# Performance work log

Hardware: AMD Instinct MI355X
Metric: run time of the kernel (lower is better)

Reference implementation:

```python
import math
import jax, jax.numpy as jnp
from jax import lax
import numpy as np

D_MODEL = 1024
BATCH = 32
SEQ = 256
DEPTH = 2
DEC_BATCH = 4
DEC_SEQ = 1024
PAST_LEN = 512

GRID_W = 64
QUERY_BLOCK = 128
ROPE_THETA = 10000.0
EPS = 1e-6
DIFF_HEADS = 4
DIFF_QK = 32
DIFF_V = 64
GQA_HEADS = 4
GQA_KV_HEADS = 2
GQA_HEAD_DIM = 64
SSM_WIDTH = 256
SSM_GROUP = 16
SSM_GROUPS = SSM_WIDTH // SSM_GROUP
SSM_STATE = 64
MLA_HEADS = 4
MLA_Q_RANK = 192
MLA_KV_RANK = 128
MLA_NOPE = 64
MLA_ROPE = 32
MLA_V = 64
MIX_WIDTH = DIFF_HEADS * DIFF_V + GQA_HEADS * GQA_HEAD_DIM + SSM_WIDTH + MLA_HEADS * MLA_V
IN_SIZES = (DIFF_HEADS * 2 * DIFF_QK, DIFF_HEADS * 2 * DIFF_QK, DIFF_HEADS * DIFF_V,
            GQA_HEADS * GQA_HEAD_DIM, GQA_KV_HEADS * GQA_HEAD_DIM, GQA_KV_HEADS * GQA_HEAD_DIM,
            SSM_WIDTH, MLA_Q_RANK, MLA_KV_RANK, MLA_ROPE)
IN_COLS = sum(IN_SIZES)
D_FF = 4 * D_MODEL
N_MOD = 6


F32 = jnp.float32


def rmsnorm(x, g):
    xf = x.astype(F32)
    y = xf * lax.rsqrt(jnp.mean(xf * xf, axis=-1, keepdims=True) + EPS)
    return (y * g.astype(F32)).astype(x.dtype)


def rope_angles(t, rot_dim):
    rows = t // GRID_W
    row = jnp.repeat(jnp.arange(rows), GRID_W).astype(F32)
    col = jnp.tile(jnp.arange(GRID_W), rows).astype(F32)
    n = rot_dim // 4
    freq = ROPE_THETA ** (-jnp.arange(n, dtype=F32) / n)
    return row[:, None] * freq, col[:, None] * freq


def apply_rope2d(x, ang_row, ang_col):
    shape = (x.shape[1],) + (1,) * (x.ndim - 3) + (ang_row.shape[-1],)
    half = x.shape[-1] // 2
    xf = x.astype(F32)

    def rot(part, ang):
        cos = jnp.cos(ang).reshape(shape)
        sin = jnp.sin(ang).reshape(shape)
        x1, x2 = jnp.split(part, 2, axis=-1)
        return jnp.concatenate([x1 * cos - x2 * sin, x1 * sin + x2 * cos], axis=-1)

    out = jnp.concatenate([rot(xf[..., :half], ang_row), rot(xf[..., half:], ang_col)], axis=-1)
    return out.astype(x.dtype)


def attend(q, k, v, scale):
    b, tq, hq, dk = q.shape
    hkv = k.shape[2]
    g = hq // hkv
    dv = v.shape[-1]
    qb = min(QUERY_BLOCK, tq)
    nb = tq // qb
    qs = (q.astype(F32) * scale).reshape(b, nb, qb, hkv, g, dk).transpose(1, 0, 2, 3, 4, 5)
    kf = k.astype(F32)
    vf = v.astype(F32)

    def block(qblk):
        s = jnp.einsum('bqhgd,bkhd->bhgqk', qblk, kf)
        p = jax.nn.softmax(s, axis=-1)
        return jnp.einsum('bhgqk,bkhd->bqhgd', p, vf)

    o = lax.map(block, qs)
    return o.transpose(1, 0, 2, 3, 4, 5).reshape(b, tq, hq, dv)


def diff_attention(q, k, v, p, lam_init):
    lam = (jnp.exp(jnp.sum(p['diff_lq1'].astype(F32) * p['diff_lk1'].astype(F32)))
           - jnp.exp(jnp.sum(p['diff_lq2'].astype(F32) * p['diff_lk2'].astype(F32))) + lam_init)
    scale = DIFF_QK ** -0.5
    o1 = attend(q[..., 0, :], k[..., 0, :], v, scale)
    o2 = attend(q[..., 1, :], k[..., 1, :], v, scale)
    o = rmsnorm(o1 - lam * o2, p['diff_subln_g']) * (1.0 - lam_init)
    return o.reshape(o.shape[0], o.shape[1], -1)


def mla_expand(ckv_n, k_rope, w_ukv):
    b, t, _ = ckv_n.shape
    kv = (ckv_n @ w_ukv).reshape(b, t, MLA_HEADS, MLA_NOPE + MLA_V)
    k_nope, v = kv[..., :MLA_NOPE], kv[..., MLA_NOPE:]
    k_r = jnp.broadcast_to(k_rope[:, :, None, :], (b, t, MLA_HEADS, MLA_ROPE)).astype(k_nope.dtype)
    return jnp.concatenate([k_nope, k_r], axis=-1), v


def _linrec(e1, e2):
    a1, b1 = e1
    a2, b2 = e2
    return a1 * a2, a2 * b1 + b2


def ssm_scan(u, a_re, a_im, log_dt, b_re, b_im, c_re, c_im, h0):
    lam = lax.complex(a_re.astype(F32), a_im.astype(F32))
    dt = jnp.exp(log_dt.astype(F32))[:, None]
    a_bar = jnp.exp(lam * dt)
    b_bar = ((a_bar - 1.0) / lam)[..., None] * lax.complex(b_re.astype(F32), b_im.astype(F32))
    c_mat = lax.complex(c_re.astype(F32), c_im.astype(F32))
    bu = jnp.einsum('gpc,btgc->btgp', b_bar, u.astype(jnp.complex64))
    bu = bu.at[:, 0].add(a_bar * h0)
    a_seq = jnp.broadcast_to(a_bar, bu.shape)
    _, h = lax.associative_scan(_linrec, (a_seq, bu), axis=1)
    y = jnp.einsum('gcp,btgp->btgc', c_mat, h).real
    return y, h[:, -1]


def ssm_mixer(u, h0_re, h0_im, p):
    b, t, _ = u.shape
    uf = u.astype(F32).reshape(b, t, SSM_GROUPS, SSM_GROUP)
    h0 = lax.complex(h0_re.astype(F32), h0_im.astype(F32))
    ys, finals = [], []
    for d in range(2):
        ud = uf if d == 0 else jnp.flip(uf, axis=1)
        y, h_last = ssm_scan(ud, p['ssm_a_re'][d], p['ssm_a_im'][d], p['ssm_log_dt'][d],
                             p['ssm_b_re'][d], p['ssm_b_im'][d], p['ssm_c_re'][d], p['ssm_c_im'][d],
                             h0[:, d])
        ys.append(y if d == 0 else jnp.flip(y, axis=1))
        finals.append(h_last)
    y = ys[0] + ys[1] + uf * p['ssm_d'].astype(F32).reshape(SSM_GROUPS, SSM_GROUP)
    g = jax.nn.gelu(y.reshape(b, t, SSM_WIDTH))
    z = g @ p['ssm_w_glu'].astype(F32)
    out = z[..., :SSM_WIDTH] * jax.nn.sigmoid(z[..., SSM_WIDTH:])
    h_fin = jnp.stack(finals, axis=1)
    return out, h_fin.real, h_fin.imag


def token_mixers(h, p, lam_init, ctx, angs):
    b, t, _ = h.shape
    idx = np.cumsum(IN_SIZES)[:-1].tolist()
    dq, dk, dv, gq, gk, gv, u, cq, ckv, kr = jnp.split(h @ p['w_in'], idx, axis=-1)
    dq = dq.reshape(b, t, DIFF_HEADS, 2, DIFF_QK)
    dk = dk.reshape(b, t, DIFF_HEADS, 2, DIFF_QK)
    dv = dv.reshape(b, t, DIFF_HEADS, DIFF_V)
    gq = rmsnorm(gq.reshape(b, t, GQA_HEADS, GQA_HEAD_DIM), p['gqa_qn_g'])
    gk = rmsnorm(gk.reshape(b, t, GQA_KV_HEADS, GQA_HEAD_DIM), p['gqa_kn_g'])
    gv = gv.reshape(b, t, GQA_KV_HEADS, GQA_HEAD_DIM)
    ckv_n = rmsnorm(ckv, p['mla_kvn_g'])
    mq = (rmsnorm(cq, p['mla_qn_g']) @ p['mla_w_uq']).reshape(b, t, MLA_HEADS, MLA_NOPE + MLA_ROPE)
    own = (dk.reshape(b, t, DIFF_HEADS, 2 * DIFF_QK), dv, gk, gv, ckv_n, kr)
    if angs is not None:
        a_diff, a_gqa, a_mla = angs
        dq = apply_rope2d(dq, *a_diff)
        dk = apply_rope2d(dk, *a_diff)
        gq = apply_rope2d(gq, *a_gqa)
        gk = apply_rope2d(gk, *a_gqa)
        mq = jnp.concatenate([mq[..., :MLA_NOPE], apply_rope2d(mq[..., MLA_NOPE:], *a_mla)], axis=-1)
        kr = apply_rope2d(kr, *a_mla)
    mk, mv = mla_expand(ckv_n, kr, p['mla_w_ukv'])
    if ctx is None:
        h0_re = jnp.zeros((b, 2, SSM_GROUPS, SSM_STATE), F32)
        h0_im = jnp.zeros((b, 2, SSM_GROUPS, SSM_STATE), F32)
    else:
        c_dk, c_dv, c_gk, c_gv, c_ckv, c_kr, h0_re, h0_im = ctx
        dk = jnp.concatenate([c_dk.reshape(b, -1, DIFF_HEADS, 2, DIFF_QK), dk], axis=1)
        dv = jnp.concatenate([c_dv, dv], axis=1)
        gk = jnp.concatenate([c_gk, gk], axis=1)
        gv = jnp.concatenate([c_gv, gv], axis=1)
        c_mk, c_mv = mla_expand(c_ckv, c_kr, p['mla_w_ukv'])
        mk = jnp.concatenate([c_mk, mk], axis=1)
        mv = jnp.concatenate([c_mv, mv], axis=1)
    o_diff = diff_attention(dq, dk, dv, p, lam_init)
    o_gqa = attend(gq, gk, gv, GQA_HEAD_DIM ** -0.5).reshape(b, t, -1)
    o_ssm, hT_re, hT_im = ssm_mixer(u, h0_re, h0_im, p)
    o_mla = attend(mq, mk, mv, (MLA_NOPE + MLA_ROPE) ** -0.5).reshape(b, t, -1)
    mixed = jnp.concatenate([o_diff, o_gqa, o_ssm, o_mla], axis=-1).astype(h.dtype)
    return mixed @ p['w_out'], own + (hT_re, hT_im)


def sq_relu_mlp(h, p):
    a = jax.nn.relu(h @ p['mlp_w1'])
    return (a * a) @ p['mlp_w2']


def adaln(cond, p):
    return jax.nn.silu(cond.astype(F32)) @ p['w_ada'] + p['b_ada']


def layer(x, mod, p, lam_init, ctx, angs):
    sh1, sc1, g1, sh2, sc2, g2 = jnp.split(mod.astype(x.dtype), N_MOD, axis=-1)
    h = rmsnorm(x, p['norm1_g']) * (1.0 + sc1) + sh1
    mix, st = token_mixers(h, p, lam_init, ctx, angs)
    x = x + g1 * mix
    h = rmsnorm(x, p['norm2_g']) * (1.0 + sc2) + sh2
    x = x + g2 * sq_relu_mlp(h, p)
    return x, st


def setup_inputs(seed: int = 0) -> dict:
    key = jax.random.key(seed)
    ks = iter(jax.random.split(key, 64))
    L, G, P, C = DEPTH, SSM_GROUPS, SSM_STATE, SSM_GROUP

    def nrm(shape, scale=1.0):
        return jax.random.normal(next(ks), shape, F32) * scale

    def gain(shape):
        return 1.0 + nrm(shape, 0.02)

    return {
        'x_prompt': nrm((BATCH, SEQ, D_MODEL)),
        'x_sample': nrm((DEC_BATCH, DEC_SEQ, D_MODEL)),
        'cache_diff_k': nrm((DEC_BATCH, L, PAST_LEN, DIFF_HEADS, 2 * DIFF_QK)),
        'cache_diff_v': nrm((DEC_BATCH, L, PAST_LEN, DIFF_HEADS, DIFF_V)),
        'cache_gqa_k': nrm((DEC_BATCH, L, PAST_LEN, GQA_KV_HEADS, GQA_HEAD_DIM)),
        'cache_gqa_v': nrm((DEC_BATCH, L, PAST_LEN, GQA_KV_HEADS, GQA_HEAD_DIM)),
        'cache_mla_ckv': nrm((DEC_BATCH, L, PAST_LEN, MLA_KV_RANK)),
        'cache_mla_krope': nrm((DEC_BATCH, L, PAST_LEN, MLA_ROPE)),
        'state_ssm_re': nrm((DEC_BATCH, L, 2, G, P), 0.3),
        'state_ssm_im': nrm((DEC_BATCH, L, 2, G, P), 0.3),
        'c': nrm((DEC_BATCH, D_MODEL)),
        'c_ctx': nrm((D_MODEL,)),
        'norm1_g': gain((L, D_MODEL)),
        'norm2_g': gain((L, D_MODEL)),
        'w_ada': nrm((L, D_MODEL, N_MOD * D_MODEL), 0.5 * D_MODEL ** -0.5),
        'b_ada': nrm((L, N_MOD * D_MODEL), 0.02),
        'w_in': nrm((L, D_MODEL, IN_COLS), D_MODEL ** -0.5),
        'w_out': nrm((L, MIX_WIDTH, D_MODEL), MIX_WIDTH ** -0.5),
# ... rest of the reference not shown
```

## Files before the change

### kernel.hip

```cpp
#include <hip/hip_runtime.h>
#include <hip/hip_cooperative_groups.h>
#include <cstdio>
namespace cg = cooperative_groups;

#ifndef MEGA
#define MEGA 1
#endif

#define DI __device__ __forceinline__
typedef unsigned short u16;
typedef __attribute__((ext_vector_type(8))) short bf16x8;
typedef __attribute__((ext_vector_type(4))) short bf16x4;
typedef __attribute__((ext_vector_type(2))) __bf16 bf2_t;
typedef __attribute__((ext_vector_type(2))) float f32x2;
typedef __attribute__((ext_vector_type(4))) float f32x4;
typedef __attribute__((ext_vector_type(16))) float f32x16;
typedef __attribute__((ext_vector_type(4))) unsigned u32x4;
typedef __attribute__((ext_vector_type(2))) unsigned u32x2;

#define MFMA32(a, b, c) __builtin_amdgcn_mfma_f32_32x32x16_bf16((a), (b), (c), 0, 0, 0)
#define MFMA16(a, b, c) __builtin_amdgcn_mfma_f32_16x16x32_bf16((a), (b), (c), 0, 0, 0)

constexpr int NT = 12288;
constexpr int NCTX = 8192;
// ... 19 lines not shown
constexpr size_t al256(size_t x) { return (x + 255) & ~(size_t)255; }
constexpr size_t OFF_MOD = 0;
constexpr size_t OFF_CTR = al256(OFF_MOD + 2 * 5 * 6144 * 4);
constexpr size_t OFF_BAR = al256(OFF_CTR + 256);
constexpr size_t OFF_ROPE = al256(OFF_BAR + 3456 * 4);
constexpr size_t OFF_ABAR = al256(OFF_ROPE + 2 * 64 * 16 * 8);
constexpr size_t OFF_ATAB = al256(OFF_ABAR + 64 * 64 * 8);
constexpr size_t OFF_CTAB = al256(OFF_ATAB + 64 * 128 * 16 * 2);
constexpr size_t OFF_WIN = al256(OFF_CTAB + 64 * 16 * 128 * 2);
constexpr size_t OFF_WOUT = al256(OFF_WIN + (size_t)2 * 1920 * 1024 * 2);
constexpr size_t OFF_W1 = al256(OFF_WOUT + (size_t)2 * 1024 * 1024 * 2);
constexpr size_t OFF_W2 = al256(OFF_W1 + (size_t)2 * 4096 * 1024 * 2);
constexpr size_t OFF_WUQ = al256(OFF_W2 + (size_t)2 * 4096 * 1024 * 2);
constexpr size_t OFF_WUKV = al256(OFF_WUQ + (size_t)2 * 384 * 192 * 2);
constexpr size_t OFF_WGLU = al256(OFF_WUKV + (size_t)2 * 512 * 128 * 2);
constexpr size_t OFF_H = al256(OFF_WGLU + (size_t)2 * 512 * 256 * 2);
constexpr size_t OFF_MIXED = OFF_H;
constexpr size_t OFF_BIG = al256(OFF_H + (size_t)NT * 1024 * 2);
constexpr size_t OFF_PROJ = OFF_BIG;
constexpr size_t OFF_DQ = al256(OFF_PROJ + (size_t)NT * NP * 4);
constexpr size_t OFF_DKB = al256(OFF_DQ + (size_t)NT * 256 * 2);
constexpr size_t OFF_DVT = al256(OFF_DKB + (size_t)NKR * 256 * 2);
constexpr size_t OFF_GQ = al256(OFF_DVT + (size_t)NKR * 256 * 2);
constexpr size_t OFF_GKB = al256(OFF_GQ + (size_t)NT * 256 * 2);
constexpr size_t OFF_GVT = al256(OFF_GKB + (size_t)NKR * 128 * 2);
constexpr size_t OFF_MQ = al256(OFF_GVT + (size_t)NKR * 128 * 2);
constexpr size_t OFF_MKB = al256(OFF_MQ + (size_t)NT * 384 * 2);
constexpr size_t OFF_MVT = al256(OFF_MKB + (size_t)NKR * 384 * 2);
constexpr size_t OFF_CQN = al256(OFF_MVT + (size_t)NKR * 256 * 2);
constexpr size_t OFF_CKVN = al256(OFF_CQN + (size_t)NT * 192 * 2);
constexpr size_t OFF_YBUF = al256(OFF_CKVN + (size_t)NKR * 128 * 2);
constexpr size_t OFF_END1 = al256(OFF_YBUF + (size_t)2 * NT * 256 * 4);
constexpr size_t OFF_A = OFF_BIG;
constexpr size_t OFF_END2 = al256(OFF_A + (size_t)NT * 4096 * 2);
constexpr size_t WS_NEED = OFF_END1 > OFF_END2 ? OFF_END1 : OFF_END2;
static_assert(WS_NEED <= (size_t)256 * 1024 * 1024, "workspace over 256 MiB");

constexpr int NTHR = 512;
constexpr int NWV = NTHR / 64;
constexpr int LDS_BYTES = 8 * 32 * 132 * 4;

struct P {
  const float* in[N_IN];
  float* out;
  char* ws;
};

DI unsigned pack2(float a, float b) { f32x2 v = {a, b}; return __builtin_bit_cast(unsigned, __builtin_convertvector(v, bf2_t)); }
DI u16 f2bf(float a) { return (u16)(pack2(a, 0.f) & 0xffffu); }
DI bf16x8 pack8(f32x4 a, f32x4 b) {
  u32x4 r = {pack2(a[0], a[1]), pack2(a[2], a[3]), pack2(b[0], b[1]), pack2(b[2], b[3])};
  return __builtin_bit_cast(bf16x8, r);
}
DI u32x2 pack4(f32x4 a) { u32x2 r = {pack2(a[0], a[1]), pack2(a[2], a[3])}; return r; }
DI int get_tid() { int t = threadIdx.x; asm volatile("" : "+v"(t)); return t; }
DI float fexp2(float x) { return __builtin_amdgcn_exp2f(x); }
DI float frcp(float x) { return __builtin_amdgcn_rcpf(x); }
DI float fsigmoid(float w) { return frcp(1.f + fexp2(-w * LOG2E)); }
DI float gelu_tanh(float x) { return x * fsigmoid(1.5957691216057308f * (x + 0.044715f * x * x * x)); }
DI float wave_sum(float v) {
#pragma unroll
  for (int o = 32; o >= 1; o >>= 1) v += __shfl_xor(v, o);
  return v;
}
DI void wave_lds_fence() {
  asm volatile("s_waitcnt lgkmcnt(0)" ::: "memory");
  __builtin_amdgcn_wave_barrier();
}
DI int fetch_item(int* ctr, int lane) {
  int v = 0;
  if (lane == 0) v = atomicAdd(ctr, 1);
  return __builtin_amdgcn_readfirstlane(v);
}
DI size_t vt_off(int b_all, int head, int H) {
  if (b_all < 32) return ((size_t)(b_all * H + head) * 64) * 256;
  return (size_t)32 * H * 64 * 256 + ((size_t)((b_all - 32) * H + head) * 64) * 1536;
}
DI int mod_index(int row) { return row < NCTX ? 0 : 1 + ((row - NCTX) >> 10); }

DI void prologue(const P& p, char* smem) {
  const int tid = get_tid();
  float* fs = (float*)smem;
  constexpr int N_ADA = 384, N_TAB = 64, N_MISC = 1, N_TR = 5700;
  constexpr int TOTAL = N_ADA + N_TAB + N_MISC;
  for (int it = blockIdx.x; it < TOTAL; it += gridDim.x) {
    if (it < N_ADA) {
      const int l = it / 192, ch = it % 192;
      float* sc = fs;
      float* red = fs + 5 * 1024;
      for (int i = tid; i < 5 * 1024; i += NTHR) {
        int m = i >> 10, k = i & 1023;
        float c = (m == 0) ? p.in[I_CCTX][k] : p.in[I_C][(m - 1) * 1024 + k];
        sc[i] = c * fsigmoid(c);
      }
      __syncthreads();
      const int col = tid & 31, kg = tid >> 5;
      const float* w = p.in[I_WADA] + ((size_t)l * 1024 + kg * 64) * 6144 + ch * 32 + col;
      float a0 = 0, a1 = 0, a2 = 0, a3 = 0, a4 = 0;
#pragma unroll 16
      for (int k = 0; k < 64; ++k) {
        float wv = w[(size_t)k * 6144];
        int kk = kg * 64 + k;
        a0 += sc[kk] * wv; a1 += sc[1024 + kk] * wv; a2 += sc[2048 + kk] * wv; a3 += sc[3072 + kk] * wv; a4 += sc[4096 + kk] * wv;
      }
      red[(kg * 5 + 0) * 32 + col] = a0; red[(kg * 5 + 1) * 32 + col] = a1; red[(kg * 5 + 2) * 32 + col] = a2;
      red[(kg * 5 + 3) * 32 + col] = a3; red[(kg * 5 + 4) * 32 + col] = a4;
// ... 210 lines not shown
  __syncthreads();
  const int nk = cur.nk;
  for (int kt = 0; kt < nk; ++kt) {
    const bool early = wave < 4;
    if (early) {
      if (kt + 1 < nk) stage_td(cur, kt + 1, smem + (buf ^ 1) * 65536, tid);
      else if (has_next) stage_td(nxt, 0, smem + (buf ^ 1) * 65536, tid);
    }
    const char* as = smem + buf * 65536 + arow;
    const char* bs = smem + buf * 65536 + 32768 + brow;
#pragma unroll
    for (int ks = 0; ks < 4; ++ks) {
      const int co = (ks == 0) ? c0 : (ks == 1) ? c1 : (ks == 2) ? c2 : c3;
      bf16x8 fa[4], fb[2];
#pragma unroll
      for (int bi = 0; bi < 4; ++bi) fa[bi] = *(const bf16x8*)(as + bi * 4096 + co);
#pragma unroll
      for (int bj = 0; bj < 2; ++bj) fb[bj] = *(const bf16x8*)(bs + bj * 4096 + co);
      __builtin_amdgcn_s_setprio(1);
#pragma unroll
      for (int bi = 0; bi < 4; ++bi)
#pragma unroll
        for (int bj = 0; bj < 2; ++bj) acc[bi][bj] = MFMA32(fa[bi], fb[bj], acc[bi][bj]);
      __builtin_amdgcn_s_setprio(0);
      if (ks == 1 && !early) {
        if (kt + 1 < nk) stage_td(cur, kt + 1, smem + (buf ^ 1) * 65536, tid);
        else if (has_next) stage_td(nxt, 0, smem + (buf ^ 1) * 65536, tid);
      }
    }
    buf ^= 1;
    if (kt + 1 < nk) {
      asm volatile("s_waitcnt vmcnt(0)" ::: "memory");
      __syncthreads();
    }
  }
}

#if MEGA
#define XCD_ID()   ((int)((volatile int*)(smem + LDS_BYTES))[3])
#define XCD_RANK() ((int)((volatile int*)(smem + LDS_BYTES))[2])
#else
#define XCD_ID()   ((int)(blockIdx.x & 7))
#define XCD_RANK() ((int)(blockIdx.x >> 3))
#endif
#define EPI_IDX                                                                                        \
  const int tid = get_tid(), lane = tid & 63, wave = tid >> 6, wm = wave >> 2, wn = wave & 3, l32 = lane & 31, hh = lane >> 5; \
  (void)tid; (void)lane; (void)wave; (void)wm; (void)wn; (void)l32; (void)hh;
DI int crow(int r, int hh) { return (r & 3) + 8 * (r >> 2) + 4 * hh; }

DI void phase_g1(const P& p, int layer, char* smem) {
  EPI_IDX
  const u16* A = (const u16*)(p.ws + OFF_H);
  const u16* Bt = (const u16*)(p.ws + OFF_WIN) + (size_t)layer * 1920 * 1024;
  float* proj = (float*)(p.ws + OFF_PROJ);
  constexpr int MT = NT / 256, NTL = 8, MPX = MT / 8;
  const int xcd_ = XCD_ID(), xj_ = XCD_RANK(), xn_ = gridDim.x >> 3;
  auto tile_at = [&](int u) { TD d; d.A = A; d.B = Bt; d.lda = 1024; d.ldb = 1024; d.k0 = 0; d.nk = 16; d.m0 = (xcd_ * MPX + u % MPX) * 256; d.n0 = (u / MPX) * 256; return d; };
  int buf = 0;
  TD cur = tile_at(xj_ < MPX * NTL ? xj_ : 0);
  if (xj_ < MPX * NTL) stage_td(cur, 0, smem, tid);
  for (int u = xj_; u < MPX * NTL; u += xn_) {
    const bool has_next = (u + xn_ < MPX * NTL);
    const TD nxt = tile_at(has_next ? u + xn_ : u);
    const int m0 = cur.m0, n0 = cur.n0;
    f32x16 acc[4][2];
    gemm_stream(cur, has_next, nxt, smem, buf, acc);
    cur = nxt;
    const bool lat = m0 >= NCTX;
    const int b_all = lat ? 32 + ((m0 - NCTX) >> 10) : (m0 >> 8);
    const int nkk = lat ? 1536 : 256;
#pragma unroll
    for (int bi = 0; bi < 4; ++bi)
#pragma unroll
      for (int bj = 0; bj < 2; ++bj) {
        const int rb = m0 + wm * 128 + bi * 32;
        const int cb = n0 + wn * 64 + bj * 32;
        const int col = cb + l32;
        if (cb < NP) {
#pragma unroll
          for (int r = 0; r < 16; ++r) proj[(size_t)(rb + crow(r, hh)) * NP + col] = acc[bi][bj][r];
        }
        const bool isdv = (cb >= 512 && cb < 768), isgv = (cb >= 1152 && cb < 1280);
        if (isdv || isgv) {
          u16* vt; int f;
          if (isdv) { f = col - 512; vt = (u16*)(p.ws + OFF_DVT) + vt_off(b_all, f >> 6, 4); }
          else { f = col - 1152; vt = (u16*)(p.ws + OFF_GVT) + vt_off(b_all, f >> 6, 2); }
          vt += (size_t)(f & 63) * nkk;
#pragma unroll
          for (int j = 0; j < 4; ++j) {
            int row = rb + 16 * (j >> 1) + 8 * hh + 4 * (j & 1);
            int key = lat ? 512 + ((row - NCTX) & 1023) : (row & 255);
            f32x4 v = {acc[bi][bj][4 * j], acc[bi][bj][4 * j + 1], acc[bi][bj][4 * j + 2], acc[bi][bj][4 * j + 3]};
            *(u32x2*)(vt + key) = pack4(v);
          }
        }
      }
  }
}

DI void phase_g2(const P& p, int layer, char* smem) {
  EPI_IDX
  constexpr int T_MQ = (NT / 256) * 2, T_MKV = (NKR / 256) * 2;
  const f32x2* tab32 = (const f32x2*)(p.ws + OFF_ROPE);
  auto tile_at = [&](int t) {
    TD d; d.k0 = 0;
    if (t < T_MQ) { d.A = (const u16*)(p.ws + OFF_CQN); d.B = (const u16*)(p.ws + OFF_WUQ) + (size_t)layer * 384 * 192; d.lda = 192; d.ldb = 192; d.nk = 3; d.m0 = (t >> 1) * 256; d.n0 = (t & 1) * 256; }
    else { const int t2 = t - T_MQ; d.A = (const u16*)(p.ws + OFF_CKVN); d.B = (const u16*)(p.ws + OFF_WUKV) + (size_t)layer * 512 * 128; d.lda = 128; d.ldb = 128; d.nk = 2; d.m0 = (t2 >> 1) * 256; d.n0 = (t2 & 1) * 256; }
    return d;
  };
  int buf = 0;
  const int t_first = blockIdx.x;
  TD cur = tile_at(t_first < T_MQ + T_MKV ? t_first : 0);
  if (t_first < T_MQ + T_MKV) stage_td(cur, 0, smem, tid);
  for (int t = blockIdx.x; t < T_MQ + T_MKV; t += gridDim.x) {
    const bool has_next = (t + (int)gridDim.x < T_MQ + T_MKV);
    const TD nxt = tile_at(has_next ? t + (int)gridDim.x : t);
    f32x16 acc[4][2];
    const int m0 = cur.m0, n0 = cur.n0;
    gemm_stream(cur, has_next, nxt, smem, buf, acc);
    cur = nxt;
    if (t < T_MQ) {
      const bool lat = m0 >= NCTX;
      const float scl = 0.10206207261596575f * LOG2E;
      u16* mq = (u16*)(p.ws + OFF_MQ);
#pragma unroll
      for (int bi = 0; bi < 4; ++bi)
#pragma unroll
        for (int bj = 0; bj < 2; ++bj) {
          const int rb = m0 + wm * 128 + bi * 32;
          const int cb = n0 + wn * 64 + bj * 32;
          const int col = cb + l32;
          if (cb < 384) {
            const bool isrope = lat && ((cb % 96) == 64);
            const int e = l32, w2 = e & 15, fi = w2 & 7;
            const bool isx2 = w2 >= 8, half = e >= 16;
#pragma unroll
            for (int r = 0; r < 16; ++r) {
              float v = acc[bi][bj][r];
              const int row = rb + crow(r, hh);
              if (isrope) {
                const int tt = (row - NCTX) & 1023;
                const int pos = half ? (tt & 63) : (tt >> 6);
                const f32x2 cs = tab32[pos * 16 + fi];
                float pv = __shfl_xor(v, 8);
                v = v * cs[0] + (isx2 ? pv : -pv) * cs[1];
              }
              mq[(size_t)row * 384 + col] = f2bf(v * scl);
            }
          }
        }
    } else {
      const bool lat = m0 >= NCTX;
      const int b_all = lat ? 32 + (m0 - NCTX) / 1536 : (m0 >> 8);
      const int nkk = lat ? 1536 : 256;
      const int kbase = lat ? (m0 - NCTX) % 1536 : (m0 & 255);
      u16* mk = (u16*)(p.ws + OFF_MKB);
#pragma unroll
      for (int bi = 0; bi < 4; ++bi)
#pragma unroll
        for (int bj = 0; bj < 2; ++bj) {
          const int rloc = wm * 128 + bi * 32;
          const int cb = n0 + wn * 64 + bj * 32;
          const int head = cb >> 7, wc = (cb & 127) + l32;
          if ((cb & 127) < 64) {
#pragma unroll
            for (int r = 0; r < 16; ++r) mk[(size_t)(m0 + rloc + crow(r, hh)) * 384 + head * 96 + wc] = f2bf(acc[bi][bj][r]);
          } else {
            u16* vt = (u16*)(p.ws + OFF_MVT) + vt_off(b_all, head, 4) + (size_t)(wc - 64) * nkk + kbase + rloc;
#pragma unroll
            for (int j = 0; j < 4; ++j) {
              f32x4 v = {acc[bi][bj][4 * j], acc[bi][bj][4 * j + 1], acc[bi][bj][4 * j + 2], acc[bi][bj][4 * j + 3]};
              *(u32x2*)(vt + 16 * (j >> 1) + 8 * hh + 4 * (j & 1)) = pack4(v);
            }
          }
        }
    }
  }
  {
    const int gw = blockIdx.x * NWV + wave, nw = gridDim.x * NWV;
    const f32x4 dd = *(const f32x4*)(p.in[I_SSMD] + layer * 256 + lane * 4);
    for (int row = gw; row < NT; row += nw) {
      const float* y0 = (const float*)(p.ws + OFF_YBUF) + (size_t)row * 256 + lane * 4;
      float* prow = (float*)(p.ws + OFF_PROJ) + (size_t)row * NP;
      f32x4 a = *(const f32x4*)y0, b = *(const f32x4*)(y0 + (size_t)NT * 256), c = *(const f32x4*)(prow + 1280 + lane * 4);
      f32x4 sv = a + b + c * dd;
      f32x4 g = {gelu_tanh(sv[0]), gelu_tanh(sv[1]), gelu_tanh(sv[2]), gelu_tanh(sv[3])};
      *(u32x2*)((u16*)prow + lane * 4) = pack4(g);
    }
  }
}

DI void phase_resid(const P& p, int layer, char* smem, bool is_out) {
  EPI_IDX
  const u16* A = is_out ? (const u16*)(p.ws + OFF_MIXED) : (const u16*)(p.ws + OFF_A);
  const int K = is_out ? 1024 : 4096;
  const u16* Bt = is_out ? (const u16*)(p.ws + OFF_WOUT) + (size_t)layer * 1024 * 1024 : (const u16*)(p.ws + OFF_W2) + (size_t)layer * 1024 * 4096;
  constexpr int MT = NT / 256, NTL = 4, MPX = MT / 8, NU = MPX * NTL;
  const int xcd_ = XCD_ID(), xj_ = XCD_RANK(), xn_ = gridDim.x >> 3;
  auto tile_at = [&](int u) {
    TD d; d.A = A; d.B = Bt; d.lda = K; d.ldb = K; d.nk = K / 64; d.k0 = 0;
    d.n0 = (u % NTL) * 256;
    d.m0 = (xcd_ * MPX + u / NTL) * 256;
    return d;
  };
  int buf = 0;
  TD cur = tile_at(xj_ < NU ? xj_ : 0);
  if (xj_ < NU) stage_td(cur, 0, smem, tid);
  for (int u = xj_; u < NU; u += xn_) {
    const bool has_next = (u + xn_ < NU);
    const TD nxt = tile_at(has_next ? u + xn_ : u);
    const int m0 = cur.m0, n0 = cur.n0;
    f32x16 acc[4][2];
    gemm_stream(cur, has_next, nxt, smem, buf, acc);
    cur = nxt;
    const float* gate = (const float*)(p.ws + OFF_MOD) + ((size_t)layer * 5 + mod_index(m0)) * 6144 + (is_out ? 2048 : 5120);
#pragma unroll
    for (int bi = 0; bi < 4; ++bi)
#pragma unroll
      for (int bj = 0; bj < 2; ++bj) {
        const int rb = m0 + wm * 128 + bi * 32;
        const int col = n0 + wn * 64 + bj * 32 + l32;
        const float g = gate[col];
        float rv[16];
#pragma unroll
        for (int r = 0; r < 16; ++r) rv[r] = p.out[(size_t)(rb + crow(r, hh)) * 1024 + col];
#pragma unroll
        for (int r = 0; r < 16; ++r) p.out[(size_t)(rb + crow(r, hh)) * 1024 + col] = rv[r] + g * acc[bi][bj][r];
      }
  }
}

DI void phase_g5(const P& p, int layer, char* smem) {
  EPI_IDX
  const u16* A = (const u16*)(p.ws + OFF_H);
  const u16* Bt = (const u16*)(p.ws + OFF_W1) + (size_t)layer * 4096 * 1024;
  u16* a = (u16*)(p.ws + OFF_A);
  constexpr int MT = NT / 256, NTL = 16, MPX = MT / 8;
  const int xcd_ = XCD_ID(), xj_ = XCD_RANK(), xn_ = gridDim.x >> 3;
  auto tile_at = [&](int u) { TD d; d.A = A; d.B = Bt; d.lda = 1024; d.ldb = 1024; d.k0 = 0; d.nk = 16; d.m0 = (xcd_ * MPX + u % MPX) * 256; d.n0 = (u / MPX) * 256; return d; };
  int buf = 0;
// ... 12 lines not shown
      for (int bj = 0; bj < 2; ++bj) {
        const int rb = m0 + wm * 128 + bi * 32;
        const int col = n0 + wn * 64 + bj * 32 + l32;
#pragma unroll
        for (int r = 0; r < 16; ++r) {
          float v = fmaxf(acc[bi][bj][r], 0.f);
          a[(size_t)(rb + crow(r, hh)) * 4096 + col] = f2bf(v * v);
        }
      }
  }
}

template <int R>
DI f32x4 rope4(f32x4 v, int lane, int t, const f32x2* tab) {
  constexpr int n = R / 4;
  const int e = (lane * 4) % R;
  const int half = e / (R / 2), w = e % (R / 2);
  const bool isx2 = w >= n;
  const int fi = w % n;
  const int pos = half ? (t & 63) : (t >> 6);
  f32x4 o;
#pragma unroll
  for (int i = 0; i < 4; ++i) {
    float pv = __shfl_xor(v[i], n / 4);
    f32x2 cs = tab[pos * 16 + fi + i];
    o[i] = v[i] * cs[0] + (isx2 ? pv : -pv) * cs[1];
  }
  return o;
}

DI void ssm_item(const P& p, int layer, int item, float* lds, int lane) {
  int b_all, r;
  if (item < 128) { b_all = 32 + item / 32; r = item % 32; } else { int it = item - 128; b_all = it / 32; r = it % 32; }
  const int dir = r >> 4, g = r & 15;
  const bool lat = b_all >= 32;
  const int T = lat ? 1024 : 256;
  const int row0 = lat ? NCTX + (b_all - 32) * 1024 : b_all * 256;
  const int tabidx = (layer * 2 + dir) * 16 + g;
  const int l32 = lane & 31, hh = lane >> 5, l16 = lane & 15, q4 = lane >> 4;
  const u16* atab = (const u16*)(p.ws + OFF_ATAB) + (size_t)tabidx * 128 * 16;
  const u16* ctab = (const u16*)(p.ws + OFF_CTAB) + (size_t)tabidx * 16 * 128;
  bf16x8 af[4], cf[4];
#pragma unroll
  for (int blk = 0; blk < 4; ++blk) af[blk] = *(const bf16x8*)(atab + (blk * 32 + l32) * 16 + hh * 8);
#pragma unroll
  for (int kk = 0; kk < 4; ++kk) cf[kk] = *(const bf16x8*)(ctab + l16 * 128 + kk * 32 + q4 * 8);
  const float* ab = (const float*)(p.ws + OFF_ABAR) + ((size_t)tabidx * 64 + lane) * 2;
  const float ar = ab[0], ai = ab[1];
  float hr = 0.f, hi = 0.f;
  if (lat) {
    size_t idx = ((size_t)((b_all - 32) * 2 + layer) * 2 + dir) * 1024 + g * 64 + lane;
    hr = p.in[I_SRE][idx]; hi = p.in[I_SIM][idx];
  }
  const float* proj = (const float*)(p.ws + OFF_PROJ);
  float* ybuf = (float*)(p.ws + OFF_YBUF) + (size_t)dir * NT * 256;
  f32x16 zero16;
#pragma unroll
  for (int i = 0; i < 16; ++i) zero16[i] = 0.f;
  f32x4 u0, u1;
  {
    const int t = dir ? (T - 1 - l32) : l32;
    const float* up = proj + (size_t)(row0 + t) * NP + 1280 + g * 16 + hh * 8;
    u0 = *(const f32x4*)up; u1 = *(const f32x4*)(up + 4);
  }
  for (int ch = 0; ch < T / 32; ++ch) {
    {
      bf16x8 uf = pack8(u0, u1);
      if (ch + 1 < T / 32) {
        const int n = (ch + 1) * 32 + l32;
        const int t = dir ? (T - 1 - n) : n;
        const float* up = proj + (size_t)(row0 + t) * NP + 1280 + g * 16 + hh * 8;
        u0 = *(const f32x4*)up; u1 = *(const f32x4*)(up + 4);
      }
#pragma unroll
      for (int blk = 0; blk < 4; ++blk) {
        f32x16 d = MFMA32(af[blk], uf, zero16);
#pragma unroll
        for (int j = 0; j < 4; ++j) {
          f32x4 v = {d[4 * j], d[4 * j + 1], d[4 * j + 2], d[4 * j + 3]};
          *(f32x4*)(lds + l32 * 132 + blk * 32 + 8 * j + 4 * hh) = v;
        }
      }
    }
    wave_lds_fence();
#pragma unroll
    for (int s = 0; s < 32; ++s) {
      f32x2 bu = *(const f32x2*)(lds + s * 132 + 2 * lane);
      float nr = ar * hr - ai * hi + bu[0];
      float ni = ar * hi + ai * hr + bu[1];
      hr = nr; hi = ni;
      f32x2 hv = {hr, hi};
      *(f32x2*)(lds + s * 132 + 2 * lane) = hv;
    }
    wave_lds_fence();
#pragma unroll
    for (int tb = 0; tb < 2; ++tb) {
      f32x4 y = {0.f, 0.f, 0.f, 0.f};
#pragma unroll
      for (int kk = 0; kk < 4; ++kk) {
        const float* hp = lds + (tb * 16 + l16) * 132 + kk * 32 + q4 * 8;
        f32x4 a0 = *(const f32x4*)hp, a1 = *(const f32x4*)(hp + 4);
        y = MFMA16(cf[kk], pack8(a0, a1), y);
      }
      const int n2 = ch * 32 + tb * 16 + l16;
      const int t2 = dir ? (T - 1 - n2) : n2;
      *(f32x4*)(ybuf + (size_t)(row0 + t2) * 256 + g * 16 + q4 * 4) = y;
    }
    wave_lds_fence();
  }
  if (!lat) {
    size_t idx = ((size_t)(b_all * 2 + layer) * 2 + dir) * 1024 + g * 64 + lane;
    p.out[O_SRE + idx] = hr;
    p.out[O_SIM + idx] = hi;
  }
}

DI void pp_row(const P& p, int layer, int row, int lane) {
  const float* pr = (const float*)(p.ws + OFF_PROJ) + (size_t)row * NP;
  const bool lat = row >= NCTX;
  int b, t, keyrow;
  if (!lat) { b = row >> 8; t = row & 255; keyrow = row; }
  else { int rr = row - NCTX; b = rr >> 10; t = rr & 1023; keyrow = NCTX + b * 1536 + 512 + t; }
  const f32x2* tab32 = (const f32x2*)(p.ws + OFF_ROPE);
  const f32x2* tab64 = tab32 + 64 * 16;
  const size_t orow = (size_t)(b * 2 + layer) * 256 + t;
  const f32x4 z4 = {0.f, 0.f, 0.f, 0.f};
  f32x4 v_dq = *(const f32x4*)(pr + lane * 4);
  f32x4 v_dk = *(const f32x4*)(pr + 256 + lane * 4);
  f32x4 v_dv = *(const f32x4*)(pr + 512 + lane * 4);
  f32x4 v_gq = *(const f32x4*)(pr + 768 + lane * 4);
  f32x4 v_gk = lane < 32 ? *(const f32x4*)(pr + 1024 + lane * 4) : z4;
  f32x4 v_gv = lane < 32 ? *(const f32x4*)(pr + 1152 + lane * 4) : z4;
  f32x4 v_cq = lane < 48 ? *(const f32x4*)(pr + 1536 + lane * 4) : z4;
  f32x4 v_ckv = lane < 32 ? *(const f32x4*)(pr + 1728 + lane * 4) : z4;
  f32x4 v_kr = lane < 8 ? *(const f32x4*)(pr + 1856 + lane * 4) : z4;
  const f32x4 g_q = *(const f32x4*)(p.in[I_QNG] + layer * 64 + (lane & 15) * 4);
  const f32x4 g_k = *(const f32x4*)(p.in[I_KNG] + layer * 64 + (lane & 15) * 4);
  const f32x4 g_cq = lane < 48 ? *(const f32x4*)(p.in[I_MQNG] + layer * 192 + lane * 4) : z4;
  const f32x4 g_ckv = lane < 32 ? *(const f32x4*)(p.in[I_MKVNG] + layer * 128 + lane * 4) : z4;
  f32x2 cs32[4], cs64[4];
  {
    const int e32 = (lane * 4) & 31, w32 = e32 & 15, p32 = (e32 >> 4) ? (t & 63) : (t >> 6), f32i = w32 & 7;
    const int e64 = (lane * 4) & 63, w64 = e64 & 31, p64 = (e64 >> 5) ? (t & 63) : (t >> 6), f64i = w64 & 15;
    const f32x2 one = {1.f, 0.f};
#pragma unroll
    for (int i = 0; i < 4; ++i) {
      cs32[i] = lat ? tab32[p32 * 16 + f32i + i] : one;
      cs64[i] = lat ? tab64[p64 * 16 + f64i + i] : one;
    }
  }
  const bool x2_32 = ((lane * 4) & 15) >= 8, x2_64 = ((lane * 4) & 31) >= 16;
  auto rope32 = [&](f32x4 v) {
    f32x4 o;
#pragma unroll
    for (int i = 0; i < 4; ++i) { float pv = __shfl_xor(v[i], 2); o[i] = v[i] * cs32[i][0] + (x2_32 ? pv : -pv) * cs32[i][1]; }
    return o;
  };
  auto rope64 = [&](f32x4 v) {
    f32x4 o;
#pragma unroll
    for (int i = 0; i < 4; ++i) { float pv = __shfl_xor(v[i], 4); o[i] = v[i] * cs64[i][0] + (x2_64 ? pv : -pv) * cs64[i][1]; }
    return o;
  };
  if (!lat) {
    *(f32x4*)(p.out + O_DK + orow * 256 + lane * 4) = v_dk;
    *(f32x4*)(p.out + O_DV + orow * 256 + lane * 4) = v_dv;
    if (lane < 32) *(f32x4*)(p.out + O_GV + orow * 128 + lane * 4) = v_gv;
    if (lane < 8) *(f32x4*)(p.out + O_KR + orow * 32 + lane * 4) = v_kr;
  }
  {
    f32x4 v = v_dq;
    if (lat) v = rope32(v);
    v = v * (0.17677669529663687f * LOG2E);
    *(u32x2*)((u16*)(p.ws + OFF_DQ) + (size_t)row * 256 + lane * 4) = pack4(v);
  }
  {
    f32x4 v = v_dk;
    if (lat) v = rope32(v);
    *(u32x2*)((u16*)(p.ws + OFF_DKB) + (size_t)keyrow * 256 + lane * 4) = pack4(v);
  }
  {
    f32x4 v = v_gq;
    float ss = v[0] * v[0] + v[1] * v[1] + v[2] * v[2] + v[3] * v[3];
    ss += __shfl_xor(ss, 1); ss += __shfl_xor(ss, 2); ss += __shfl_xor(ss, 4); ss += __shfl_xor(ss, 8);
    float r = rsqrtf(ss * (1.f / 64.f) + EPSF);
    v = v * r * g_q;
    if (lat) v = rope64(v);
    v = v * (0.125f * LOG2E);
// ... 243 lines not shown
#pragma unroll
        for (int j = 0; j < 4; ++j) {
          const int dv = db * 32 + 8 * j + 4 * hh;
          f32x4 g = *(const f32x4*)(p.in[I_SUBLN] + layer * 64 + dv);
          f32x4 v = {o[db][4 * j] * rr * g[0], o[db][4 * j + 1] * rr * g[1], o[db][4 * j + 2] * rr * g[2], o[db][4 * j + 3] * rr * g[3]};
          *(u32x2*)(dst + dv) = pack4(v);
        }
    }
    __syncthreads();
  } else if (kind == 1) {
    const int q0 = tok0 + qblk * 256 + wave * 32;
    const u16* Q = (const u16*)(p.ws + OFF_GQ) + (size_t)(q0 + l32) * 256 + hd * 64 + hh * 8;
    bf16x8 qf[4];
#pragma unroll
    for (int s2 = 0; s2 < 4; ++s2) qf[s2] = *(const bf16x8*)(Q + s2 * 16);
    attn_block<64, 64>((const u16*)(p.ws + OFF_GKB) + (size_t)keyrow0 * 128 + (hd >> 1) * 64, 128, (const u16*)(p.ws + OFF_GVT) + vt_off(b_all, hd >> 1, 2), nk, qf, 0,
                       smem, tid, o, ls);
    store_o((u16*)(p.ws + OFF_MIXED) + (size_t)(q0 + l32) * 1024 + 256 + hd * 64, o, 1.f / ls, hh);
  } else {
    const int q0 = tok0 + qblk * 256 + wave * 32;
    const u16* Q = (const u16*)(p.ws + OFF_MQ) + (size_t)(q0 + l32) * 384 + hd * 96 + hh * 8;
    bf16x8 qf[6];
#pragma unroll
    for (int s2 = 0; s2 < 6; ++s2) qf[s2] = *(const bf16x8*)(Q + s2 * 16);
    attn_block<96, 96>((const u16*)(p.ws + OFF_MKB) + (size_t)keyrow0 * 384 + hd * 96, 384, (const u16*)(p.ws + OFF_MVT) + vt_off(b_all, hd, 4), nk, qf, 0,
                       smem, tid, o, ls);
    store_o((u16*)(p.ws + OFF_MIXED) + (size_t)(q0 + l32) * 1024 + 768 + hd * 64, o, 1.f / ls, hh);
  }
}

DI void phase_at(const P& p, int layer, char* smem) {
  EPI_IDX
  constexpr int N_ITEMS = 768;
  if (gridDim.x == 256) {
    const int b = blockIdx.x;
    attn_item(p, layer, b, smem, tid);
    __syncthreads();
    if (b < 128) {
      attn_item(p, layer, 256 + b, smem, tid); __syncthreads();
      attn_item(p, layer, 512 + b, smem, tid); __syncthreads();
      attn_item(p, layer, 640 + b, smem, tid); __syncthreads();
    } else if (b < 192) {
      attn_item(p, layer, 256 + 128 + 2 * (b - 128), smem, tid); __syncthreads();
      attn_item(p, layer, 256 + 128 + 2 * (b - 128) + 1, smem, tid); __syncthreads();
    }
  } else {
    for (int item = blockIdx.x; item < N_ITEMS; item += gridDim.x) {
      attn_item(p, layer, item, smem, tid);
      __syncthreads();
    }
  }
  {
    constexpr int T_GLU = (NT / 256) * 2;
    auto tile_at = [&](int t) { TD d; d.A = (const u16*)(p.ws + OFF_PROJ); d.lda = NP * 2; d.B = (const u16*)(p.ws + OFF_WGLU) + (size_t)layer * 512 * 256; d.ldb = 256; d.k0 = 0; d.nk = 4; d.m0 = (t >> 1) * 256; d.n0 = (t & 1) * 256; return d; };
    int buf = 0;
    const int t0 = (int)gridDim.x - 1 - (int)blockIdx.x;
    TD cur = tile_at(t0 < T_GLU ? t0 : 0);
    if (t0 < T_GLU) stage_td(cur, 0, smem, tid);
    for (int t = t0; t < T_GLU; t += gridDim.x) {
      const bool has_next = (t + (int)gridDim.x < T_GLU);
      const TD nxt = tile_at(has_next ? t + (int)gridDim.x : t);
      const int m0 = cur.m0, n0 = cur.n0;
      f32x16 acc[4][2];
      gemm_stream(cur, has_next, nxt, smem, buf, acc);
      cur = nxt;
      u16* mixed = (u16*)(p.ws + OFF_MIXED);
      const int q = (n0 + wn * 64) >> 6;
#pragma unroll
      for (int bi = 0; bi < 4; ++bi) {
        const int rb = m0 + wm * 128 + bi * 32;
#pragma unroll
        for (int r = 0; r < 16; ++r) {
          float z = acc[bi][0][r], g = acc[bi][1][r];
          mixed[(size_t)(rb + crow(r, hh)) * 1024 + 512 + q * 32 + l32] = f2bf(z * fsigmoid(g));
        }
      }
    }
  }
}

#define XB_TMO      128
#define XB_XCNT(j)  (256  + 64 * (j))
#define XB_XSUB(j)  (1280 + 64 * (j))
#define XB_XGEN(j)  (2304 + 64 * (j))
#define XB_TOP      3328
#define XB_TOPGEN   3392
#define XCD_BAR_WORDS 3456
#define XB_SPIN_CAP (1u << 22)
#define LAS __attribute__((address_space(3)))
DI unsigned xb_ld(unsigned* p) { return __hip_atomic_load(p, __ATOMIC_RELAXED, __HIP_MEMORY_SCOPE_AGENT); }
DI unsigned xb_add(unsigned* p, unsigned v) { return __hip_atomic_fetch_add(p, v, __ATOMIC_RELAXED, __HIP_MEMORY_SCOPE_AGENT); }
DI unsigned xb_xcc_id() { return (unsigned)__builtin_amdgcn_s_getreg((3 << 11) | 20) & 0xFu; }
#define XB_SPIN(cond, bar) do { unsigned _sp = 0; while (cond) { __builtin_amdgcn_s_sleep(1); \
    if ((++_sp & 255u) == 0u) { if (xb_ld(&(bar)[XB_TMO])) break; if (_sp > XB_SPIN_CAP) { atomicAdd(&(bar)[XB_TMO], 1u); break; } } } } while (0)
struct XcdBarrier { unsigned* bar; unsigned x; volatile LAS unsigned* st; };
DI XcdBarrier xcd_barrier_post(unsigned* bar, volatile LAS unsigned* st) {
  XcdBarrier b; b.bar = bar; b.x = xb_xcc_id(); b.st = st;
  if (threadIdx.x == 0) st[2] = xb_add(&bar[XB_XCNT(b.x)], 1u);
  return b;
}
DI void xcd_barrier_complete(unsigned* bar, unsigned x, unsigned& nloc, unsigned& nx) {
  const unsigned G = gridDim.x * gridDim.y * gridDim.z;
  unsigned sum, cnt, mine, sp = 0u;
  for (;;) {
    sum = 0u; cnt = 0u; mine = 0u;
#pragma unroll
    for (unsigned j = 0; j < 16; ++j) { const unsigned c = xb_ld(&bar[XB_XCNT(j)]); sum += c; cnt += (c > 0u) ? 1u : 0u; mine = (j == x) ? c : mine; }
    if (sum == G) break;
    __builtin_amdgcn_s_sleep(1);
    if ((++sp & 255u) == 0u) { if (xb_ld(&bar[XB_TMO])) break; if (sp > XB_SPIN_CAP) { atomicAdd(&bar[XB_TMO], 1u); break; } }
  }
  nloc = mine > 0u ? mine : 1u; nx = cnt > 0u ? cnt : 1u;
}
DI void xcd_barrier(const XcdBarrier& b) {
  asm volatile("s_waitcnt vmcnt(0)" ::: "memory");
  __syncthreads();
  if (threadIdx.x == 0) {
    unsigned* bar = b.bar;
    __builtin_amdgcn_s_waitcnt(0);
    unsigned nloc = b.st[0], nx = b.st[1];
    if (nloc == 0u) { xcd_barrier_complete(bar, b.x, nloc, nx); b.st[0] = nloc; b.st[1] = nx; }
    const unsigned old = xb_add(&bar[XB_XSUB(b.x)], 1u);
    const unsigned gen = old / nloc;
    if (old + 1u == (gen + 1u) * nloc) {
      __builtin_amdgcn_fence(__ATOMIC_RELEASE, "agent");
      asm volatile("s_waitcnt vmcnt(0)" ::: "memory");
      const unsigned og = xb_add(&bar[XB_TOP], 1u);
      const unsigned tg = og / nx;
      if (og + 1u == (tg + 1u) * nx) xb_add(&bar[XB_TOPGEN], 1u);
      else XB_SPIN(xb_ld(&bar[XB_TOPGEN]) == tg, bar);
      __builtin_amdgcn_fence(__ATOMIC_ACQUIRE, "agent");
      xb_add(&bar[XB_XGEN(b.x)], 1u);
      asm volatile("s_waitcnt vmcnt(0)" ::: "memory");
    } else {
      XB_SPIN(xb_ld(&bar[XB_XGEN(b.x)]) == gen, bar);
      __builtin_amdgcn_fence(__ATOMIC_ACQUIRE, "agent");
      asm volatile("s_waitcnt vmcnt(0)" ::: "memory");
    }
  }
  __syncthreads();
}

DI void run_phase(const P& p_, int ph, int layer, char* smem) {
  P p = p_;
  asm volatile("" : "+s"(p.ws), "+s"(p.out));
  switch (ph) {
    case 0: prologue(p, smem); break;
    case 1: norm_phase(p, layer, 0); break;
    case 2: phase_g1(p, layer, smem); break;
    case 3: phase_pp(p, layer, smem); break;
    case 4: phase_g2(p, layer, smem); break;
    case 5: phase_at(p, layer, smem); break;
    case 6: phase_resid(p, layer, smem, true); break;
    case 7: norm_phase(p, layer, 1); break;
    case 8: phase_g5(p, layer, smem); break;
    case 9: phase_resid(p, layer, smem, false); break;
    case 10: norm_phase(p, 0, 2); break;
  }
}

extern __shared__ __attribute__((aligned(16))) char dyn_smem[];

__global__ void __launch_bounds__(512) fwd_mega(P p) {
  if (p.ws == nullptr) { cg::grid_group grid = cg::this_grid(); grid.sync(); }
  volatile LAS unsigned* st = (volatile LAS unsigned*)(dyn_smem + LDS_BYTES);
  if (threadIdx.x == 0) { st[0] = 0u; st[1] = 0u; st[2] = 0u; st[3] = 0u; }
  __syncthreads();
  XcdBarrier xb = xcd_barrier_post((unsigned*)(p.ws + OFF_BAR), st);
  run_phase(p, 0, 0, dyn_smem);
  xcd_barrier(xb);
  if (threadIdx.x == 0) {
    unsigned* bar = (unsigned*)(p.ws + OFF_BAR);
    bool ok = (gridDim.x & 7u) == 0u;
    for (unsigned j = 0; j < 16; ++j) { const unsigned c = xb_ld(&bar[XB_XCNT(j)]); ok = ok && (c == (j < 8 ? gridDim.x >> 3 : 0u)); }
    if (ok) st[3] = xb.x; else { st[2] = blockIdx.x >> 3; st[3] = blockIdx.x & 7u; }
  }
  __syncthreads();
  for (int l = 0; l < 2; ++l) {
    for (int ph = 1; ph <= 9; ++ph) {
      run_phase(p, ph, l, dyn_smem);
      xcd_barrier(xb);
    }
  }
  run_phase(p, 10, 0, dyn_smem);
}

#if !MEGA
__global__ void __launch_bounds__(512) fwd_phase(P p, int ph, int layer) { run_phase(p, ph, layer, dyn_smem); }
#endif

extern "C" void kernel_launch(void* const* d_in, const int* in_sizes, int n_in, void* d_out, int out_size, void* d_ws, size_t ws_size,
                              hipStream_t stream) {
  static int grid_blocks = 0;
  if (!grid_blocks) {
    int dev = 0, cus = 0, per_cu = 0;
    (void)hipGetDevice(&dev);
    (void)hipDeviceGetAttribute(&cus, hipDeviceAttributeMultiprocessorCount, dev);
    (void)hipFuncSetAttribute((const void*)fwd_mega, hipFuncAttributeMaxDynamicSharedMemorySize, LDS_BYTES + 16);
// ... 26 lines not shown
```

Baseline: 1.337 ms.

## Store combined input projection in bf16 instead of fp32

The projection buffer written by the first GEMM epilogue is now stored as bf16. The SSM scan, the per-row postprocessing and the GELU/GLU stages are updated to read bf16, and the GLU GEMM's A stride shrinks accordingly. This halves the traffic for writing and reading the large projection intermediate, at the cost of rounding the pre-activation values to bf16 before rotary, norms and the SSM input. It also preloads the scan's LDS inputs into registers, rewrites the complex recurrence with FMAs, and changes how the pointer-opacity asm barrier is applied to the workspace pointers.

```diff
diff --git a/kernel.hip b/kernel.hip
--- a/kernel.hip
+++ b/kernel.hip
@@ -95,6 +95,11 @@
   u32x4 r = {pack2(a[0], a[1]), pack2(a[2], a[3]), pack2(b[0], b[1]), pack2(b[2], b[3])};
   return __builtin_bit_cast(bf16x8, r);
 }
+DI f32x4 ld4bf(const u16* p) {
+  const u32x2 w = *(const u32x2*)p;
+  f32x4 r = {__uint_as_float(w[0] << 16), __uint_as_float(w[0] & 0xffff0000u), __uint_as_float(w[1] << 16), __uint_as_float(w[1] & 0xffff0000u)};
+  return r;
+}
 DI u32x2 pack4(f32x4 a) { u32x2 r = {pack2(a[0], a[1]), pack2(a[2], a[3])}; return r; }
 DI int get_tid() { int t = threadIdx.x; asm volatile("" : "+v"(t)); return t; }
 DI float fexp2(float x) { return __builtin_amdgcn_exp2f(x); }
@@ -411,7 +416,7 @@
   EPI_IDX
   const u16* A = (const u16*)(p.ws + OFF_H);
   const u16* Bt = (const u16*)(p.ws + OFF_WIN) + (size_t)layer * 1920 * 1024;
-  float* proj = (float*)(p.ws + OFF_PROJ);
+  u16* proj = (u16*)(p.ws + OFF_PROJ);
   constexpr int MT = NT / 256, NTL = 8, MPX = MT / 8;
   const int xcd_ = XCD_ID(), xj_ = XCD_RANK(), xn_ = gridDim.x >> 3;
   auto tile_at = [&](int u) { TD d; d.A = A; d.B = Bt; d.lda = 1024; d.ldb = 1024; d.k0 = 0; d.nk = 16; d.m0 = (xcd_ * MPX + u % MPX) * 256; d.n0 = (u / MPX) * 256; return d; };
@@ -437,7 +442,7 @@
         const int col = cb + l32;
         if (cb < NP) {
 #pragma unroll
-          for (int r = 0; r < 16; ++r) proj[(size_t)(rb + crow(r, hh)) * NP + col] = acc[bi][bj][r];
+          for (int r = 0; r < 16; ++r) proj[(size_t)(rb + crow(r, hh)) * NP + col] = f2bf(acc[bi][bj][r]);
         }
         const bool isdv = (cb >= 512 && cb < 768), isgv = (cb >= 1152 && cb < 1280);
         if (isdv || isgv) {
@@ -540,11 +545,11 @@
     const f32x4 dd = *(const f32x4*)(p.in[I_SSMD] + layer * 256 + lane * 4);
     for (int row = gw; row < NT; row += nw) {
       const float* y0 = (const float*)(p.ws + OFF_YBUF) + (size_t)row * 256 + lane * 4;
-      float* prow = (float*)(p.ws + OFF_PROJ) + (size_t)row * NP;
-      f32x4 a = *(const f32x4*)y0, b = *(const f32x4*)(y0 + (size_t)NT * 256), c = *(const f32x4*)(prow + 1280 + lane * 4);
+      u16* prow = (u16*)(p.ws + OFF_PROJ) + (size_t)row * NP;
+      f32x4 a = *(const f32x4*)y0, b = *(const f32x4*)(y0 + (size_t)NT * 256), c = ld4bf(prow + 1280 + lane * 4);
       f32x4 sv = a + b + c * dd;
       f32x4 g = {gelu_tanh(sv[0]), gelu_tanh(sv[1]), gelu_tanh(sv[2]), gelu_tanh(sv[3])};
-      *(u32x2*)((u16*)prow + lane * 4) = pack4(g);
+      *(u32x2*)(prow + lane * 4) = pack4(g);
     }
   }
 }
@@ -663,25 +668,23 @@
     size_t idx = ((size_t)((b_all - 32) * 2 + layer) * 2 + dir) * 1024 + g * 64 + lane;
     hr = p.in[I_SRE][idx]; hi = p.in[I_SIM][idx];
   }
-  const float* proj = (const float*)(p.ws + OFF_PROJ);
+  const u16* proj = (const u16*)(p.ws + OFF_PROJ);
   float* ybuf = (float*)(p.ws + OFF_YBUF) + (size_t)dir * NT * 256;
   f32x16 zero16;
 #pragma unroll
   for (int i = 0; i < 16; ++i) zero16[i] = 0.f;
-  f32x4 u0, u1;
+  bf16x8 un;
   {
     const int t = dir ? (T - 1 - l32) : l32;
-    const float* up = proj + (size_t)(row0 + t) * NP + 1280 + g * 16 + hh * 8;
-    u0 = *(const f32x4*)up; u1 = *(const f32x4*)(up + 4);
+    un = *(const bf16x8*)(proj + (size_t)(row0 + t) * NP + 1280 + g * 16 + hh * 8);
   }
   for (int ch = 0; ch < T / 32; ++ch) {
     {
-      bf16x8 uf = pack8(u0, u1);
+      bf16x8 uf = un;
       if (ch + 1 < T / 32) {
         const int n = (ch + 1) * 32 + l32;
         const int t = dir ? (T - 1 - n) : n;
-        const float* up = proj + (size_t)(row0 + t) * NP + 1280 + g * 16 + hh * 8;
-        u0 = *(const f32x4*)up; u1 = *(const f32x4*)(up + 4);
+        un = *(const bf16x8*)(proj + (size_t)(row0 + t) * NP + 1280 + g * 16 + hh * 8);
       }
 #pragma unroll
       for (int blk = 0; blk < 4; ++blk) {
@@ -694,14 +697,18 @@
       }
     }
     wave_lds_fence();
-#pragma unroll
-    for (int s = 0; s < 32; ++s) {
-      f32x2 bu = *(const f32x2*)(lds + s * 132 + 2 * lane);
-      float nr = ar * hr - ai * hi + bu[0];
-      float ni = ar * hi + ai * hr + bu[1];
-      hr = nr; hi = ni;
-      f32x2 hv = {hr, hi};
-      *(f32x2*)(lds + s * 132 + 2 * lane) = hv;
+    {
+      f32x2 bu[32];
+#pragma unroll
+      for (int s = 0; s < 32; ++s) bu[s] = *(const f32x2*)(lds + s * 132 + 2 * lane);
+#pragma unroll
+      for (int s = 0; s < 32; ++s) {
+        const float nr = __builtin_fmaf(ar, hr, __builtin_fmaf(-ai, hi, bu[s][0]));
+        const float ni = __builtin_fmaf(ar, hi, __builtin_fmaf(ai, hr, bu[s][1]));
+        hr = nr; hi = ni;
+        f32x2 hv = {hr, hi};
+        *(f32x2*)(lds + s * 132 + 2 * lane) = hv;
+      }
     }
     wave_lds_fence();
 #pragma unroll
@@ -727,7 +734,7 @@
 }
 
 DI void pp_row(const P& p, int layer, int row, int lane) {
-  const float* pr = (const float*)(p.ws + OFF_PROJ) + (size_t)row * NP;
+  const u16* pr = (const u16*)(p.ws + OFF_PROJ) + (size_t)row * NP;
   const bool lat = row >= NCTX;
   int b, t, keyrow;
   if (!lat) { b = row >> 8; t = row & 255; keyrow = row; }
@@ -736,15 +743,15 @@
   const f32x2* tab64 = tab32 + 64 * 16;
   const size_t orow = (size_t)(b * 2 + layer) * 256 + t;
   const f32x4 z4 = {0.f, 0.f, 0.f, 0.f};
-  f32x4 v_dq = *(const f32x4*)(pr + lane * 4);
-  f32x4 v_dk = *(const f32x4*)(pr + 256 + lane * 4);
-  f32x4 v_dv = *(const f32x4*)(pr + 512 + lane * 4);
-  f32x4 v_gq = *(const f32x4*)(pr + 768 + lane * 4);
-  f32x4 v_gk = lane < 32 ? *(const f32x4*)(pr + 1024 + lane * 4) : z4;
-  f32x4 v_gv = lane < 32 ? *(const f32x4*)(pr + 1152 + lane * 4) : z4;
-  f32x4 v_cq = lane < 48 ? *(const f32x4*)(pr + 1536 + lane * 4) : z4;
-  f32x4 v_ckv = lane < 32 ? *(const f32x4*)(pr + 1728 + lane * 4) : z4;
-  f32x4 v_kr = lane < 8 ? *(const f32x4*)(pr + 1856 + lane * 4) : z4;
+  f32x4 v_dq = ld4bf(pr + lane * 4);
+  f32x4 v_dk = ld4bf(pr + 256 + lane * 4);
+  f32x4 v_dv = ld4bf(pr + 512 + lane * 4);
+  f32x4 v_gq = ld4bf(pr + 768 + lane * 4);
+  f32x4 v_gk = lane < 32 ? ld4bf(pr + 1024 + lane * 4) : z4;
+  f32x4 v_gv = lane < 32 ? ld4bf(pr + 1152 + lane * 4) : z4;
+  f32x4 v_cq = lane < 48 ? ld4bf(pr + 1536 + lane * 4) : z4;
+  f32x4 v_ckv = lane < 32 ? ld4bf(pr + 1728 + lane * 4) : z4;
+  f32x4 v_kr = lane < 8 ? ld4bf(pr + 1856 + lane * 4) : z4;
   const f32x4 g_q = *(const f32x4*)(p.in[I_QNG] + layer * 64 + (lane & 15) * 4);
   const f32x4 g_k = *(const f32x4*)(p.in[I_KNG] + layer * 64 + (lane & 15) * 4);
   const f32x4 g_cq = lane < 48 ? *(const f32x4*)(p.in[I_MQNG] + layer * 192 + lane * 4) : z4;
@@ -1094,7 +1101,7 @@
   }
   {
     constexpr int T_GLU = (NT / 256) * 2;
-    auto tile_at = [&](int t) { TD d; d.A = (const u16*)(p.ws + OFF_PROJ); d.lda = NP * 2; d.B = (const u16*)(p.ws + OFF_WGLU) + (size_t)layer * 512 * 256; d.ldb = 256; d.k0 = 0; d.nk = 4; d.m0 = (t >> 1) * 256; d.n0 = (t & 1) * 256; return d; };
+    auto tile_at = [&](int t) { TD d; d.A = (const u16*)(p.ws + OFF_PROJ); d.lda = NP; d.B = (const u16*)(p.ws + OFF_WGLU) + (size_t)layer * 512 * 256; d.ldb = 256; d.k0 = 0; d.nk = 4; d.m0 = (t >> 1) * 256; d.n0 = (t & 1) * 256; return d; };
     int buf = 0;
     const int t0 = (int)gridDim.x - 1 - (int)blockIdx.x;
     TD cur = tile_at(t0 < T_GLU ? t0 : 0);
@@ -1185,7 +1192,10 @@
 
 DI void run_phase(const P& p_, int ph, int layer, char* smem) {
   P p = p_;
-  asm volatile("" : "+s"(p.ws), "+s"(p.out));
+  size_t zoff = 0;
+  asm volatile("" : "+s"(zoff));
+  p.ws = p_.ws + zoff;
+  p.out = p_.out + zoff;
   switch (ph) {
     case 0: prologue(p, smem); break;
     case 1: norm_phase(p, layer, 0); break;
```

Result: faster. 1.308 ms (-2.2%).
